# Optimization experiments

Hardware: AMD Instinct MI355X
Metric: run time of the kernel (lower is better)

The kernel has to match this reference:

```python
import math
import jax
import jax.numpy as jnp
from jax import lax
import numpy as np

D_MODEL = 1024
BATCH = 8
SEQ = 2048
DEPTH = 2

HEAD_DIM = 64
N_HEADS = D_MODEL // HEAD_DIM
N_MIXERS = 4
GROUP_HEADS = N_HEADS // N_MIXERS
GROUP_WIDTH = GROUP_HEADS * HEAD_DIM
D_FF = 4 * D_MODEL
NORM_EPS = 1e-6
Q_BLOCK = 128
NEG_INF = -1e30
FORCE = 1e30
TINY = 1e-30
N_BUCKETS = 32
MAX_DISTANCE = 128
N_BIAS_HEADS = 3 * GROUP_HEADS
MOBA_BLOCK = 256
MOBA_TOPK = 3
MOBA_Q_CHUNK = 64
NSA_KV_DIM = HEAD_DIM
CMP_LEN = 32
CMP_STRIDE = 16
CMP_HIDDEN = 256
SLC_LEN = 64
SLC_TOPN = 4
WINDOW = 512
DIFF_HALF = HEAD_DIM // 2
SPLIT_SIZES = ((GROUP_WIDTH,) * 3
               + (GROUP_WIDTH,) * 3
               + (GROUP_WIDTH,)
               + (NSA_KV_DIM,) * 6
               + (3 * GROUP_HEADS,)
               + (GROUP_WIDTH,) * 3)
D_IN = sum(SPLIT_SIZES)


def _rmsnorm(x, g):
    xf = x.astype(jnp.float32)
    y = xf * lax.rsqrt(jnp.mean(xf * xf, axis=-1, keepdims=True) + NORM_EPS)
    return (y * g.astype(jnp.float32)).astype(x.dtype)


def _masked_softmax(logits, mask):
    s = jnp.where(mask, logits, NEG_INF)
    m = jnp.max(s, axis=-1, keepdims=True)
    e = jnp.where(mask, jnp.exp(s - m), 0.0)
    return e / jnp.maximum(jnp.sum(e, axis=-1, keepdims=True), TINY)


def _t5_bucket(dist):
    n = jnp.maximum(dist, 0)
    max_exact = N_BUCKETS // 2
    nf = jnp.maximum(n, 1).astype(jnp.float32)
    large = max_exact + (jnp.log(nf / max_exact) / math.log(MAX_DISTANCE / max_exact)
                         * (N_BUCKETS - max_exact)).astype(jnp.int32)
    large = jnp.minimum(large, N_BUCKETS - 1)
    return jnp.where(n < max_exact, n, large)


def _rel_bias(dist, table):
    return jnp.moveaxis(table[_t5_bucket(dist)], -1, 0).astype(jnp.float32)


def _rel_bias_per_head(dist, table):
    h = table.shape[1]
    h_idx = jnp.arange(h).reshape((1, h) + (1,) * (dist.ndim - 2))
    return table.T[h_idx, _t5_bucket(dist)].astype(jnp.float32)


def _heads(t, n_heads):
    b, s, _ = t.shape
    return t.reshape(b, s, n_heads, -1).transpose(0, 2, 1, 3)


def _merge_heads(t):
    b, h, s, d = t.shape
    return t.transpose(0, 2, 1, 3).reshape(b, s, h * d)


def _q_blocks(t, block):
    b, h, s = t.shape[:3]
    t = t.reshape((b, h, s // block, block) + t.shape[3:])
    return jnp.moveaxis(t, 2, 0)


def _unblock(t):
    t = jnp.moveaxis(t, 0, 2)
    b, h, n, blk = t.shape[:4]
    return t.reshape((b, h, n * blk) + t.shape[4:])


def stick_breaking_attention(q, k, v):
    b, h, s, d = q.shape
    scale = d ** -0.5
    kpos = jnp.arange(s)

    def one_block(args):
        qb, i = args
        qpos = i * Q_BLOCK + jnp.arange(Q_BLOCK)
        z = jnp.einsum('bhqd,bhkd->bhqk', qb, k).astype(jnp.float32) * scale
        mask = kpos[None, :] < qpos[:, None]
        log_keep = jnp.where(mask, -jax.nn.softplus(z), 0.0)
        suffix = lax.cumsum(log_keep, axis=3, reverse=True) - log_keep
        a = jnp.where(mask, jnp.exp(jax.nn.log_sigmoid(z) + suffix), 0.0)
        return jnp.einsum('bhqk,bhkd->bhqd', a.astype(v.dtype), v)

    out = lax.map(one_block, (_q_blocks(q, Q_BLOCK), jnp.arange(s // Q_BLOCK)))
    return _unblock(out)


def moba_attention(q, k, v, table):
    b, h, s, d = q.shape
    scale = d ** -0.5
    n_blk = -(-s // MOBA_BLOCK)
    pad = n_blk * MOBA_BLOCK - s
    k_blk = jnp.pad(k, ((0, 0), (0, 0), (0, pad), (0, 0))).reshape(b, h, n_blk, MOBA_BLOCK, d)
    v_blk = jnp.pad(v, ((0, 0), (0, 0), (0, pad), (0, 0))).reshape(b, h, n_blk, MOBA_BLOCK, d)
    k_mean = jnp.mean(k_blk.astype(jnp.float32), axis=3)
    n_sel = min(MOBA_TOPK, n_blk - 1)
    blk_ids = jnp.arange(n_blk)
    in_blk = jnp.arange(MOBA_BLOCK)
    b_idx = jnp.arange(b)[:, None, None, None]
    h_idx = jnp.arange(h)[None, :, None, None]

    def one_chunk(args):
        qc, i = args
        qpos = i * MOBA_Q_CHUNK + jnp.arange(MOBA_Q_CHUNK)
        own = (i * MOBA_Q_CHUNK) // MOBA_BLOCK
        k_own = lax.dynamic_index_in_dim(k_blk, own, axis=2, keepdims=False)
        v_own = lax.dynamic_index_in_dim(v_blk, own, axis=2, keepdims=False)
        dist_own = qpos[:, None] - (own * MOBA_BLOCK + in_blk)[None, :]
        s_own = (jnp.einsum('bhqd,bhkd->bhqk', qc, k_own).astype(jnp.float32) * scale
                 + _rel_bias(dist_own, table)[None])
        m_own = jnp.broadcast_to(dist_own >= 0, s_own.shape)
        if n_sel == 0:
            p = _masked_softmax(s_own, m_own)
            return jnp.einsum('bhqk,bhkd->bhqd', p.astype(v.dtype), v_own)
        gate = jnp.einsum('bhqd,bhnd->bhqn', qc.astype(jnp.float32), k_mean)
        gate = jnp.where(blk_ids < own, gate, NEG_INF)
        _, sel = lax.top_k(gate, n_sel)
        k_sel = k_blk[b_idx, h_idx, sel]
        v_sel = v_blk[b_idx, h_idx, sel]
        sel_pos = sel[..., None] * MOBA_BLOCK + in_blk
        dist_sel = qpos[:, None, None] - sel_pos
        s_sel = (jnp.einsum('bhqd,bhqnkd->bhqnk', qc, k_sel).astype(jnp.float32) * scale
                 + _rel_bias_per_head(dist_sel, table))
        m_sel = jnp.broadcast_to((sel < own)[..., None], s_sel.shape)
        n_flat = n_sel * MOBA_BLOCK
        s_all = jnp.concatenate([s_sel.reshape(b, h, MOBA_Q_CHUNK, n_flat), s_own], axis=-1)
        m_all = jnp.concatenate([m_sel.reshape(b, h, MOBA_Q_CHUNK, n_flat), m_own], axis=-1)
        p = _masked_softmax(s_all, m_all)
        p_sel = p[..., :n_flat].reshape(s_sel.shape)
        p_own = p[..., n_flat:]
        return (jnp.einsum('bhqnk,bhqnkd->bhqd', p_sel.astype(v.dtype), v_sel)
                + jnp.einsum('bhqk,bhkd->bhqd', p_own.astype(v.dtype), v_own))

    out = lax.map(one_chunk, (_q_blocks(q, MOBA_Q_CHUNK), jnp.arange(s // MOBA_Q_CHUNK)))
    return _unblock(out)


def nsa_attention(q, k_c, v_c, k_s, v_s, k_w, v_w, gates, pos_k, pos_v, wk1, wk2, wv1, wv2, table):
    b, h, s, d = q.shape
    scale = d ** -0.5
    tpos = jnp.arange(s)
    n_cmp = (s - CMP_LEN) // CMP_STRIDE + 1
    cmp_idx = np.arange(n_cmp)[:, None] * CMP_STRIDE + np.arange(CMP_LEN)[None, :]
    cmp_end = jnp.asarray(cmp_idx[:, -1])

    def compress(t, pos, w1, w2):
        blocks = t[:, cmp_idx] + pos
        return jax.nn.gelu(blocks.reshape(b, n_cmp, CMP_LEN * d) @ w1) @ w2

    kc = compress(k_c, pos_k, wk1, wk2)
    vc = compress(v_c, pos_v, wv1, wv2)
    dist_c = tpos[:, None] - cmp_end[None, :]
    s_c = (jnp.einsum('bhtd,bcd->bhtc', q, kc).astype(jnp.float32) * scale
           + _rel_bias(dist_c, table)[None])
    p_c = _masked_softmax(s_c, dist_c >= 0)
    o_cmp = jnp.einsum('bhtc,bcd->bhtd', p_c.astype(vc.dtype), vc)
    n_slc = s // SLC_LEN
    n_top = min(SLC_TOPN, n_slc)
    s_start = np.arange(n_slc) * SLC_LEN
    cover = np.clip(np.minimum(cmp_idx[:, -1][:, None], (s_start + SLC_LEN - 1)[None, :])
                    - np.maximum(cmp_idx[:, 0][:, None], s_start[None, :]) + 1, 0, None) / CMP_LEN
    importance = jnp.einsum('btc,cj->btj', jnp.sum(p_c, axis=1), jnp.asarray(cover, jnp.float32))
    own = tpos // SLC_LEN
    blk = jnp.arange(n_slc)
    imp = jnp.where(blk[None, :] == own[:, None], FORCE,
                    jnp.where(blk[None, :] < own[:, None], importance, NEG_INF))
    _, sel = lax.top_k(imp, n_top)
    n_qb = s // Q_BLOCK
    sel_b = sel.reshape(b, n_qb, Q_BLOCK, n_top).transpose(1, 0, 2, 3)
    ks_blk = k_s.reshape(b, n_slc, SLC_LEN, d)
    vs_blk = v_s.reshape(b, n_slc, SLC_LEN, d)
    kw_pad = jnp.pad(k_w, ((0, 0), (WINDOW, 0), (0, 0)))
    vw_pad = jnp.pad(v_w, ((0, 0), (WINDOW, 0), (0, 0)))
    b_idx = jnp.arange(b)[:, None, None]
    in_slc = jnp.arange(SLC_LEN)
    in_win = jnp.arange(WINDOW + Q_BLOCK)

    def one_block(args):
        qb, selc, i = args
        qpos = i * Q_BLOCK + jnp.arange(Q_BLOCK)
        k_sel = ks_blk[b_idx, selc]
        v_sel = vs_blk[b_idx, selc]
        dist_s = qpos[:, None, None] - (selc[..., None] * SLC_LEN + in_slc)
        s_s = (jnp.einsum('bhqd,bqnkd->bhqnk', qb, k_sel).astype(jnp.float32) * scale
               + jnp.moveaxis(table[_t5_bucket(dist_s)], -1, 1).astype(jnp.float32))
        m_s = jnp.broadcast_to((dist_s >= 0)[:, None], s_s.shape)
        flat = (b, h, Q_BLOCK, n_top * SLC_LEN)
        p_s = _masked_softmax(s_s.reshape(flat), m_s.reshape(flat)).reshape(s_s.shape)
        o_s = jnp.einsum('bhqnk,bqnkd->bhqd', p_s.astype(v_sel.dtype), v_sel)
        kw = lax.dynamic_slice_in_dim(kw_pad, i * Q_BLOCK, WINDOW + Q_BLOCK, axis=1)
        vw = lax.dynamic_slice_in_dim(vw_pad, i * Q_BLOCK, WINDOW + Q_BLOCK, axis=1)
        kpos = i * Q_BLOCK - WINDOW + in_win
        dist_w = qpos[:, None] - kpos[None, :]
        m_w = (dist_w >= 0) & (dist_w < WINDOW) & (kpos[None, :] >= 0)
        s_w = (jnp.einsum('bhqd,bkd->bhqk', qb, kw).astype(jnp.float32) * scale
               + _rel_bias(dist_w, table)[None])
        p_w = _masked_softmax(s_w, m_w)
        o_w = jnp.einsum('bhqk,bkd->bhqd', p_w.astype(vw.dtype), vw)
        return o_s, o_w

    o_slc, o_win = lax.map(one_block, (_q_blocks(q, Q_BLOCK), sel_b, jnp.arange(n_qb)))
    o_slc, o_win = _unblock(o_slc), _unblock(o_win)
    g = jax.nn.sigmoid(gates.astype(jnp.float32)).reshape(b, s, 3, h).transpose(2, 0, 3, 1)[..., None]
    g = g.astype(q.dtype)
    return g[0] * o_cmp + g[1] * o_slc + g[2] * o_win


def diff_attention(q, k, v, lam, table):
    s = q.shape[2]
    scale = q.shape[-1] ** -0.5
    kpos = jnp.arange(s)

    def one_block(args):
        qb, i = args
        qpos = i * Q_BLOCK + jnp.arange(Q_BLOCK)
        dist = qpos[:, None] - kpos[None, :]
        sc = (jnp.einsum('bhqcd,bhkcd->bhcqk', qb, k).astype(jnp.float32) * scale
              + _rel_bias(dist, table)[None, :, None])
        p = _masked_softmax(sc, dist >= 0)
        w = p[:, :, 0] - lam * p[:, :, 1]
        return jnp.einsum('bhqk,bhkd->bhqd', w.astype(v.dtype), v)

    out = lax.map(one_block, (_q_blocks(q, Q_BLOCK), jnp.arange(s // Q_BLOCK)))
# ... rest of the reference not shown
```

## Files before the change

### kernel.hip

```cpp
#include <hip/hip_runtime.h>
#include <hip/hip_cooperative_groups.h>
#include <cstdio>
#include <cstdint>
namespace cg = cooperative_groups;

namespace pg8 {
#define PG8_LAS __attribute__((address_space(3)))
typedef unsigned short bf16_t;
typedef short bf16x8 __attribute__((ext_vector_type(8)));
typedef float f32x4 __attribute__((ext_vector_type(4)));
typedef unsigned u32x4 __attribute__((ext_vector_type(4)));
constexpr int BM = 256, BK = 64, HALF = 128, HTB = HALF * BK * 2  , STAGE_BYTES = 8 * HTB, NXCD = 8, WGM = 8;

__host__ __device__ __forceinline__ int lds_byte(int r, int c) { const int st = (r >> 4) * 2 + (c >> 5), rr = r & 15, cc = c & 31, ob = rr * 64 + cc * 2; return st * 1024 + (ob ^ (((ob >> 9) & 1) << 5)); }
__host__ __device__ __forceinline__ void stage_rc(int b, int& R, int& C) { const int st = b / 1024, sb = b % 1024, swz = sb ^ (((sb >> 9) & 1) << 5); R = (st >> 1) * 16 + swz / 64; C = (st & 1) * 32 + (swz % 64) / 2; }
__host__ __device__ __forceinline__ int perm32(int rho) { const int n = rho >> 4, i = rho & 15; return 8 * (i >> 2) + 4 * n + (i & 3); }

struct Unit { int pm, pn; };
struct Gemm { const bf16_t* A; const bf16_t* Bt; int M, N, K; };

struct StaticOrder {
    int nM, nN, nwg, G, c;
    __host__ __device__ void init(int M, int N, int G_, int c_) { nM = M / BM; nN = N / BM; nwg = nM * nN; G = G_; c = c_; }
    __host__ __device__ bool next(int i, Unit& u) const {
// ... 208 lines not shown
}
__device__ __forceinline__ int t5_bucket(int n) {
    if (n < 16) return n;
    const int large = 16 + (int)(logf((float)n * (1.0f / 16.0f)) / 2.0794415416798357f * 16.0f);
    return large < 31 ? large : 31;
}

constexpr size_t WS_BAR = 0;
#define XB_TMO      128
#define XB_XCNT(j)  (256  + 64 * (j))
#define XB_XSUB(j)  (1280 + 64 * (j))
#define XB_XGEN(j)  (2304 + 64 * (j))
#define XB_TOP      3328
#define XB_TOPGEN   3392
#define XCD_BAR_WORDS 3456
#define XB_SPIN_CAP (1u << 18)

__device__ __forceinline__ unsigned xb_ld(unsigned* p)              { return __hip_atomic_load(p, __ATOMIC_RELAXED, __HIP_MEMORY_SCOPE_AGENT); }
__device__ __forceinline__ unsigned xb_add(unsigned* p, unsigned v) { return __hip_atomic_fetch_add(p, v, __ATOMIC_RELAXED, __HIP_MEMORY_SCOPE_AGENT); }
__device__ __forceinline__ unsigned xb_xcc_id() { return (unsigned)__builtin_amdgcn_s_getreg((3 << 11) | 20) & 0xFu; }
#define XB_SPIN(cond, bar) do { unsigned _sp = 0; while (cond) { __builtin_amdgcn_s_sleep(1); \
    if ((++_sp & 255u) == 0u) { if (xb_ld(&(bar)[XB_TMO])) break; if (_sp > XB_SPIN_CAP) { atomicAdd(&(bar)[XB_TMO], 1u); break; } } } } while (0)

struct XcdBarrier {
    unsigned* bar; unsigned x;
    volatile LAS unsigned* st;
};

__device__ __forceinline__ XcdBarrier xcd_barrier_post(unsigned* bar, volatile LAS unsigned* st) {
    XcdBarrier b; b.bar = bar; b.x = xb_xcc_id(); b.st = st;
    if (threadIdx.x == 0) (void)xb_add(&bar[XB_XCNT(b.x)], 1u);
    return b;
}
__device__ __forceinline__ void xcd_barrier_complete(unsigned* bar, unsigned x, unsigned& nloc, unsigned& nx) {
    const unsigned G = gridDim.x * gridDim.y * gridDim.z;
    unsigned sum, cnt, mine, sp = 0u;
    for (;;) {
        sum = 0u; cnt = 0u; mine = 0u;
#pragma unroll
        for (unsigned j = 0; j < 16; ++j) { const unsigned c = xb_ld(&bar[XB_XCNT(j)]); sum += c; cnt += (c > 0u) ? 1u : 0u; mine = (j == x) ? c : mine; }
        if (sum == G) break;
        __builtin_amdgcn_s_sleep(1);
        if ((++sp & 255u) == 0u) { if (xb_ld(&bar[XB_TMO])) break; if (sp > XB_SPIN_CAP) { atomicAdd(&bar[XB_TMO], 1u); break; } }
    }
    nloc = mine > 0u ? mine : 1u; nx = cnt > 0u ? cnt : 1u;
}

__device__ __forceinline__ void xcd_barrier(const XcdBarrier& b) {
    asm volatile("s_waitcnt vmcnt(0)" ::: "memory");
    __syncthreads();
    if (threadIdx.x == 0) {
        unsigned* bar = b.bar;
        __builtin_amdgcn_s_waitcnt(0);
        unsigned nloc = b.st[0], nx = b.st[1];
        if (nloc == 0u) { xcd_barrier_complete(bar, b.x, nloc, nx); b.st[0] = nloc; b.st[1] = nx; }
        const unsigned old = xb_add(&bar[XB_XSUB(b.x)], 1u);
        const unsigned gen = old / nloc;
        if (old + 1u == (gen + 1u) * nloc) {
            __builtin_amdgcn_fence(__ATOMIC_RELEASE, "agent");
            asm volatile("s_waitcnt vmcnt(0)" ::: "memory");
            const unsigned og = xb_add(&bar[XB_TOP], 1u);
            const unsigned tg = og / nx;
            if (og + 1u == (tg + 1u) * nx) xb_add(&bar[XB_TOPGEN], 1u);
            else XB_SPIN(xb_ld(&bar[XB_TOPGEN]) == tg, bar);
            __builtin_amdgcn_fence(__ATOMIC_ACQUIRE, "agent");
            xb_add(&bar[XB_XGEN(b.x)], 1u);
            asm volatile("s_waitcnt vmcnt(0)" ::: "memory");
        } else {
            XB_SPIN(xb_ld(&bar[XB_XGEN(b.x)]) == gen, bar);
            __builtin_amdgcn_fence(__ATOMIC_ACQUIRE, "agent");
            asm volatile("s_waitcnt vmcnt(0)" ::: "memory");
        }
    }
    __syncthreads();
}

__device__ __forceinline__ float unit_cost(int id) { const int type = id >> 8, idx = id & 255;
    if (type == 0) return 5.6f * (float)((idx >> 5) + 1) + 1.0f;
    if (type == 1) { const int own = idx >> 3; return 5.0f + (float)(own + 1) + (float)(own + 1 < 9 ? own + 1 : 9); }
    if (type == 2) return 4.0f * (float)((idx >> 5) + 1) + 1.5f;
    return 9.0f; }
__device__ __forceinline__ int win_dest(int n) { return n < 2176 ? n : (n < 2188 ? 2944 + (n - 2176) : n - 12); }
template <bool MAP> __device__ __forceinline__ void transpose_item(const float* W, const float* g, bf16_t* WT, int K, int N, int kb, int nb, LAS float* scr, int lane) {
    const int k0 = kb * 64, n0 = nb * 32, nn = lane & 31; const bool inb = n0 + nn < N;
#pragma unroll 8
    for (int i = 0; i < 32; ++i) { const int kk = 2 * i + (lane >> 5); float v = inb ? W[(size_t)(k0 + kk) * N + n0 + nn] : 0.f; if (g) v *= g[k0 + kk]; scr[kk * 33 + nn] = v; }
    asm volatile("s_waitcnt lgkmcnt(0)" ::: "memory");
    const int c = lane & 7;
#pragma unroll
    for (int j = 0; j < 4; ++j) { const int n = (lane >> 3) + 8 * j; const LAS float* s = scr + (8 * c) * 33 + n;
        u32x4 o; o.x = pk2(s[0], s[33]); o.y = pk2(s[2 * 33], s[3 * 33]); o.z = pk2(s[4 * 33], s[5 * 33]); o.w = pk2(s[6 * 33], s[7 * 33]);
        if (n0 + n < N) { const int dest = MAP ? win_dest(n0 + n) : (n0 + n); *(u32x4*)(WT + (size_t)dest * K + k0 + 8 * c) = o; } }
    asm volatile("s_waitcnt lgkmcnt(0)" ::: "memory");
}

template <int NC> __device__ __forceinline__ float dotq(const float* q, const bf16_t* row) {
    const uint4* p = (const uint4*)row; float a = 0.f;
#pragma unroll
    for (int c = 0; c < NC; ++c) { const uint4 w = p[c];
        a = fmaf(q[8 * c + 0], bflo(w.x), a); a = fmaf(q[8 * c + 1], bfhi(w.x), a); a = fmaf(q[8 * c + 2], bflo(w.y), a); a = fmaf(q[8 * c + 3], bfhi(w.y), a);
        a = fmaf(q[8 * c + 4], bflo(w.z), a); a = fmaf(q[8 * c + 5], bfhi(w.z), a); a = fmaf(q[8 * c + 6], bflo(w.w), a); a = fmaf(q[8 * c + 7], bfhi(w.w), a); }
    return a;
}
__device__ __forceinline__ void axpy64(float* o, float p, const bf16_t* row) {
    const uint4* v = (const uint4*)row;
#pragma unroll
    for (int c = 0; c < 8; ++c) { const uint4 w = v[c];
        o[8 * c + 0] = fmaf(p, bflo(w.x), o[8 * c + 0]); o[8 * c + 1] = fmaf(p, bfhi(w.x), o[8 * c + 1]); o[8 * c + 2] = fmaf(p, bflo(w.y), o[8 * c + 2]); o[8 * c + 3] = fmaf(p, bfhi(w.y), o[8 * c + 3]);
        o[8 * c + 4] = fmaf(p, bflo(w.z), o[8 * c + 4]); o[8 * c + 5] = fmaf(p, bfhi(w.z), o[8 * c + 5]); o[8 * c + 6] = fmaf(p, bflo(w.w), o[8 * c + 6]); o[8 * c + 7] = fmaf(p, bfhi(w.w), o[8 * c + 7]); }
}
__device__ __forceinline__ void loadq64(float* q, const bf16_t* row) {
    const uint4* p = (const uint4*)row;
#pragma unroll
    for (int c = 0; c < 8; ++c) { const uint4 w = p[c]; q[8 * c + 0] = bflo(w.x); q[8 * c + 1] = bfhi(w.x); q[8 * c + 2] = bflo(w.y); q[8 * c + 3] = bfhi(w.y);
        q[8 * c + 4] = bflo(w.z); q[8 * c + 5] = bfhi(w.z); q[8 * c + 6] = bflo(w.w); q[8 * c + 7] = bfhi(w.w); }
}
__device__ __forceinline__ void store64_bf16(bf16_t* dst, const float* o, float sc) {
#pragma unroll
    for (int c = 0; c < 8; ++c) { u32x4 w; w.x = pk2(o[8 * c] * sc, o[8 * c + 1] * sc); w.y = pk2(o[8 * c + 2] * sc, o[8 * c + 3] * sc); w.z = pk2(o[8 * c + 4] * sc, o[8 * c + 5] * sc); w.w = pk2(o[8 * c + 6] * sc, o[8 * c + 7] * sc);
        *(u32x4*)(dst + 8 * c) = w; }
}
__device__ __forceinline__ int opq_tid() { int t = threadIdx.x; asm volatile("" : "+v"(t)); return t; }
template <class T> __device__ __forceinline__ T* opq(T* p) { asm volatile("" : "+s"(p)); return p; }
__device__ __forceinline__ float gelu_tanh(float x) { const float u = 0.7978845608028654f * (x + 0.044715f * x * x * x); return 0.5f * x * (1.0f + tanhf(u)); }
__device__ __forceinline__ int imin(int a, int b) { return a < b ? a : b; }
__device__ __forceinline__ int imax(int a, int b) { return a > b ? a : b; }

__device__ __forceinline__ void naive_sb(const bf16_t* proj, bf16_t* mixed, int b, int h, int t0, int lane) {
    const int t = t0 + lane; const size_t row = (size_t)b * SEQ + t;
    float q[64], o[64];
    loadq64(q, proj + row * LDP + C_SBQ + h * 64);
#pragma unroll
    for (int i = 0; i < 64; ++i) o[i] = 0.f;
    float R = 0.f;
    const bf16_t* kb = proj + (size_t)b * SEQ * LDP + C_SBK + h * 64; const bf16_t* vb = proj + (size_t)b * SEQ * LDP + C_SBV + h * 64;
    for (int s = t0 + 62; s >= 0; --s) {
        const bool act = s < t;
        const float z = dotq<8>(q, kb + (size_t)s * LDP) * 0.125f;
        const float sp = fmaxf(z, 0.f) + log1pf(expf(-fabsf(z)));
        const float a = act ? expf((z - sp) + R) : 0.f;
        if (act) R -= sp;
        axpy64(o, a, vb + (size_t)s * LDP);
        if (__all(R < -104.f)) break;
    }
    store64_bf16(mixed + row * DM + 0 + h * 64, o, 1.f);
}

__device__ __forceinline__ void naive_moba(const bf16_t* proj, const float* kmean, const float* bt, bf16_t* mixed, int b, int h, int t0, int lane) {
    const int t = t0 + lane; const size_t row = (size_t)b * SEQ + t; const int own = t0 >> 8;
    float q[64], o[64];
    loadq64(q, proj + row * LDP + C_MBQ + h * 64);
    unsigned sel = 0u;
    { float g[8];
#pragma unroll
      for (int n = 0; n < 8; ++n) { const float* km = kmean + ((size_t)(b * 4 + h) * 8 + n) * 64; float a = 0.f;
#pragma unroll
          for (int d = 0; d < 64; ++d) a = fmaf(q[d], km[d], a);
          g[n] = a; }
      for (int r = 0; r < 3; ++r) { int best = -1; float bv = -3.0e38f;
#pragma unroll
          for (int n = 0; n < 8; ++n) if (n < own && !((sel >> n) & 1u) && g[n] > bv) { bv = g[n]; best = n; }
          if (best >= 0) sel |= 1u << best; } }
    const bf16_t* kb = proj + (size_t)b * SEQ * LDP + C_MBK + h * 64; const bf16_t* vb = proj + (size_t)b * SEQ * LDP + C_MBV + h * 64;
    const float* btab = bt + (0 + h) * 128;
    float m = NEG_BIG;
    for (int n = 0; n <= own; ++n) {
        const bool mine = (n == own) || ((sel >> n) & 1u);
        if (!__any(mine)) continue;
        const int s1 = (n == own) ? t0 + 63 : n * 256 + 255;
// ... 537 lines not shown
      const int sr = tid >> 4, r = imin(tile * 32 + sr, 8 * N_CMP - 1), rb = r / N_CMP, rc = r % N_CMP, lq = (tid & 15) >> 2, dq = (tid & 3) * 16;
      const bf16_t* src = proj + ((size_t)rb * SEQ + 16 * rc + lq) * LDP + col0 + dq;
#pragma unroll 2
      for (int ch = 0; ch < 8; ++ch) {
          const u32x4 x0 = *(const u32x4*)(src + (size_t)(4 * ch) * LDP), x1 = *(const u32x4*)(src + (size_t)(4 * ch) * LDP + 8);
          const float* pp = pos + (4 * ch + lq) * 64 + dq; const f32x4 q0 = *(const f32x4*)pp, q1 = *(const f32x4*)(pp + 4), q2 = *(const f32x4*)(pp + 8), q3 = *(const f32x4*)(pp + 12);
          u32x4 y0, y1;
          y0.x = pk2(bflo(x0.x) + q0[0], bfhi(x0.x) + q0[1]); y0.y = pk2(bflo(x0.y) + q0[2], bfhi(x0.y) + q0[3]); y0.z = pk2(bflo(x0.z) + q1[0], bfhi(x0.z) + q1[1]); y0.w = pk2(bflo(x0.w) + q1[2], bfhi(x0.w) + q1[3]);
          y1.x = pk2(bflo(x1.x) + q2[0], bfhi(x1.x) + q2[1]); y1.y = pk2(bflo(x1.y) + q2[2], bfhi(x1.y) + q2[3]); y1.z = pk2(bflo(x1.z) + q3[0], bfhi(x1.z) + q3[1]); y1.w = pk2(bflo(x1.w) + q3[2], bfhi(x1.w) + q3[3]);
          LAS unsigned char* d = lds + sr * CA_STR + ((4 * ch + lq) * 64 + dq) * 2; *(LAS u32x4*)d = y0; *(LAS u32x4*)(d + 16) = y1; } }
    __syncthreads();
    f32x16 acc;
#pragma unroll
    for (int i = 0; i < 16; ++i) acc[i] = 0.f;
    { const LAS unsigned char* ap = lds + (lane & 31) * CA_STR + hi * 16; const bf16_t* bsrc = w1t + (size_t)(wave * 32 + (lane & 31)) * 2048 + hi * 8;
#pragma unroll 16
      for (int ks = 0; ks < 128; ++ks) { const bf16x8 af = *(const LAS bf16x8*)(ap + ks * 32); const bf16x8 bfr = *(const bf16x8*)(bsrc + ks * 16); acc = MFMA32(af, bfr, acc); } }
    __syncthreads();
    { const int n = wave * 32 + (lane & 31);
#pragma unroll
      for (int i = 0; i < 16; ++i) *(LAS bf16_t*)(lds + crow(i, hi) * CH_STR + n * 2) = (bf16_t)f2bf(gelu_tanh(acc[i])); }
    __syncthreads();
    if (wave < 2) {
        f32x16 o2;
#pragma unroll
        for (int i = 0; i < 16; ++i) o2[i] = 0.f;
        const LAS unsigned char* ap = lds + (lane & 31) * CH_STR + hi * 16; const bf16_t* b2p = w2t + (size_t)(wave * 32 + (lane & 31)) * 256 + hi * 8;
#pragma unroll
        for (int ks = 0; ks < 16; ++ks) { const bf16x8 af = *(const LAS bf16x8*)(ap + ks * 32); const bf16x8 bfr = *(const bf16x8*)(b2p + ks * 16); o2 = MFMA32(af, bfr, o2); }
        const int n = wave * 32 + (lane & 31);
#pragma unroll
        for (int i = 0; i < 16; ++i) { const int rr = tile * 32 + crow(i, hi); if (rr < 8 * N_CMP) outp[((size_t)(rr / N_CMP) * 128 + rr % N_CMP) * 64 + n] = (bf16_t)f2bf(o2[i]); }
    }
    __syncthreads();
}
__device__ __forceinline__ void kmean_item(const bf16_t* proj, float* kmean, int item, int lane) {
    const int n = item & 7, bh = item >> 3, b = bh >> 2, h = bh & 3;
    const bf16_t* kb = proj + ((size_t)b * SEQ + n * 256 + (lane >> 3)) * LDP + C_MBK + h * 64 + (lane & 7) * 8;
    float a[8];
#pragma unroll
    for (int i = 0; i < 8; ++i) a[i] = 0.f;
#pragma unroll 8
    for (int i = 0; i < 32; ++i) { const u32x4 w = *(const u32x4*)(kb + (size_t)(8 * i) * LDP);
        a[0] += bflo(w.x); a[1] += bfhi(w.x); a[2] += bflo(w.y); a[3] += bfhi(w.y); a[4] += bflo(w.z); a[5] += bfhi(w.z); a[6] += bflo(w.w); a[7] += bfhi(w.w); }
#pragma unroll
    for (int i = 0; i < 8; ++i) { a[i] += __shfl_xor(a[i], 8); a[i] += __shfl_xor(a[i], 16); a[i] += __shfl_xor(a[i], 32); }
    if (lane < 8) { float* o = kmean + (size_t)item * 64 + lane * 8;
        *(f32x4*)o = (f32x4){a[0], a[1], a[2], a[3]} * (1.0f / 256.0f); *(f32x4*)(o + 4) = (f32x4){a[4], a[5], a[6], a[7]} * (1.0f / 256.0f); }
}
}

__device__ __forceinline__ void prep_kmean(const bf16_t* proj, float* kmean, LAS float* scr, int item, int tid) {
    const int n = item & 7, bh = item >> 3, b = bh >> 2, h = bh & 3, d = tid & 63, part = tid >> 6;
    const bf16_t* kb = proj + ((size_t)b * SEQ + n * 256 + part * 32) * LDP + C_MBK + h * 64 + d;
    float a = 0.f;
    for (int i = 0; i < 32; ++i) a += __uint_as_float((unsigned)kb[(size_t)i * LDP] << 16);
    scr[part * 64 + d] = a;
    __syncthreads();
    if (tid < 64) { float s = 0.f;
#pragma unroll
        for (int p = 0; p < 8; ++p) s += scr[p * 64 + tid];
        kmean[(size_t)item * 64 + tid] = s * (1.0f / 256.0f); }
    __syncthreads();
}
__device__ __forceinline__ void prep_compress_naive(const bf16_t* proj, const float* pos, const float* w1, const float* w2, bf16_t* outp, int col0, LAS float* scr, int b, int c, int tid) {
    LAS float* a = scr;
    LAS float* part = scr + 2048;
    LAS float* hid = scr + 2560;
    for (int i = tid; i < 2048; i += 512) { const int l = i >> 6, d = i & 63;
        a[i] = __uint_as_float((unsigned)proj[((size_t)b * SEQ + 16 * c + l) * LDP + col0 + d] << 16) + pos[i]; }
    __syncthreads();
    { const int j = tid & 255, kh = tid >> 8; float s = 0.f; const float* w = w1 + (size_t)kh * 1024 * 256 + j; const LAS float* ap = a + kh * 1024;
      for (int k = 0; k < 1024; ++k) s = fmaf(ap[k], w[(size_t)k * 256], s);
      part[kh * 256 + j] = s; }
    __syncthreads();
    if (tid < 256) hid[tid] = gelu_tanh(part[tid] + part[256 + tid]);
    __syncthreads();
    if (tid < 64) { float s = 0.f;
        for (int j = 0; j < 256; ++j) s = fmaf(hid[j], w2[j * 64 + tid], s);
        outp[((size_t)b * 128 + c) * 64 + tid] = (bf16_t)f2bf(s); }
    __syncthreads();
}

__global__ void __launch_bounds__(512, 2) hybrid_fwd(Args args) {
    extern __shared__ __attribute__((aligned(16))) unsigned char lds_raw[];
    cg::grid_group grid = cg::this_grid();
    LAS unsigned char* lds = (LAS unsigned char*)lds_raw;
    volatile LAS unsigned* xb_st = (volatile LAS unsigned*)(lds + LDS_BYTES - 16);
    if (threadIdx.x < 2) xb_st[threadIdx.x] = 0u;
    __syncthreads();
    if (threadIdx.x == 0) (void)xb_add(&((unsigned*)(opq(args.ws) + WS_BAR))[XB_XCNT(xb_xcc_id())], 1u);
#define XBAR() do { XcdBarrier xb_; xb_.bar = (unsigned*)(opq(args.ws) + WS_BAR); xb_.x = xb_xcc_id(); xb_.st = xb_st; xcd_barrier(xb_); } while (0)

    {
        const int tid = opq_tid(), lane = tid & 63, wave = __builtin_amdgcn_readfirstlane(tid >> 6), G = gridDim.x, bid = blockIdx.x, gw = bid * 8 + wave, NGW = G * 8;
        unsigned char* ws = opq(args.ws);
        float* rowss = (float*)(ws + WS_ROWSS); float* bt = (float*)(ws + WS_BIAS); bf16_t* xb = (bf16_t*)(ws + WS_XB);
        const float* x_in = args.in[0]; const float* rel_bias = args.in[15];
        for (int i = bid * 512 + tid; i < 4 * M_TOK; i += G * 512) rowss[M_TOK + i] = 0.f;
        for (int i = bid * 512 + tid; i < 12 * 128; i += G * 512) { const int col = i >> 7, d = i & 127; bt[i] = rel_bias[t5_bucket(d) * 12 + col]; }
        if (bid == 0 && wave < DEPTH) { const float* lv = args.in[13] + wave * 128; float a = 0.f, c2 = 0.f;
            if (lane < 32) { a = lv[lane] * lv[32 + lane]; c2 = lv[64 + lane] * lv[96 + lane]; }
            a = wave_sum(a); c2 = wave_sum(c2);
            if (lane == 0) ((float*)(ws + WS_LAM))[wave] = expf(a) - expf(c2) + (0.8f - 0.6f * expf(-0.3f * (float)wave)); }
        LAS float* scr = (LAS float*)lds + wave * (64 * 33);
        constexpr int T_IN = 16 * 93, T_OUT = 16 * 32, T_UP = 16 * 128, T_DOWN = 64 * 32, T_C1 = 32 * 8, T_C2 = 4 * 2, T_LAYER = T_IN + T_OUT + T_UP + T_DOWN + 2 * T_C1 + 2 * T_C2;
        for (int it = gw; it < DEPTH * T_LAYER; it += NGW) {
            const int layer = it / T_LAYER; int r = it % T_LAYER;
            if (r < T_IN) { transpose_item<true>(args.in[1] + (size_t)layer * DM * D_IN, args.in[5] + layer * DM, (bf16_t*)(ws + WS_WIN) + (size_t)layer * LDP * DM, DM, D_IN, r / 93, r % 93, scr, lane); continue; } r -= T_IN;
            if (r < T_OUT) { transpose_item<false>(args.in[2] + (size_t)layer * DM * DM, nullptr, (bf16_t*)(ws + WS_WOUT) + (size_t)layer * DM * DM, DM, DM, r / 32, r % 32, scr, lane); continue; } r -= T_OUT;
            if (r < T_UP) { transpose_item<false>(args.in[3] + (size_t)layer * DM * DFF, args.in[6] + layer * DM, (bf16_t*)(ws + WS_WUP) + (size_t)layer * DFF * DM, DM, DFF, r / 128, r % 128, scr, lane); continue; } r -= T_UP;
            if (r < T_DOWN) { transpose_item<false>(args.in[4] + (size_t)layer * DFF * DM, nullptr, (bf16_t*)(ws + WS_WDOWN) + (size_t)layer * DM * DFF, DFF, DM, r / 32, r % 32, scr, lane); continue; } r -= T_DOWN;
            if (r < 2 * T_C1) { const int kv = r / T_C1; r %= T_C1; transpose_item<false>(args.in[kv ? 11 : 9] + (size_t)layer * 2048 * 256, nullptr, (bf16_t*)(ws + WS_CW1) + (size_t)(layer * 2 + kv) * 256 * 2048, 2048, 256, r / 8, r % 8, scr, lane); continue; } r -= 2 * T_C1;
            { const int kv = r / T_C2; r %= T_C2; transpose_item<false>(args.in[kv ? 12 : 10] + (size_t)layer * 256 * 64, nullptr, (bf16_t*)(ws + WS_CW2) + (size_t)(layer * 2 + kv) * 64 * 256, 256, 64, r / 2, r % 2, scr, lane); }
        }
        for (int m = gw; m < M_TOK; m += NGW) {
            const f32x4* xr = (const f32x4*)(x_in + (size_t)m * DM) + lane; f32x4 v[4]; float s = 0.f;
#pragma unroll
            for (int j = 0; j < 4; ++j) { v[j] = xr[64 * j]; s += (v[j].x * v[j].x + v[j].y * v[j].y) + (v[j].z * v[j].z + v[j].w * v[j].w); }
            s = wave_sum(s); if (lane == 0) rowss[m] = s;
            unsigned long long* o8 = (unsigned long long*)(xb + (size_t)m * DM) + lane;
#pragma unroll
            for (int j = 0; j < 4; ++j) o8[64 * j] = (unsigned long long)pk2(v[j].x, v[j].y) | ((unsigned long long)pk2(v[j].z, v[j].w) << 32);
        }
    }
    if (args.ws == nullptr) grid.sync();
    XBAR();

    for (int layer = 0; layer < DEPTH; ++layer) {
#ifndef NO_P1
        { unsigned char* ws = opq(args.ws); const int G = gridDim.x, bid = blockIdx.x;
          pg8::Gemm g{(const bf16_t*)(ws + WS_XB), (const bf16_t*)(ws + WS_WIN) + (size_t)layer * LDP * DM, M_TOK, LDP, DM}; pg8::StaticOrder S; S.init(M_TOK, LDP, G, bid);
          pg8::EpiScale<0> E{(bf16_t*)(ws + WS_PROJ), LDP, (const float*)(ws + WS_ROWSS) + (size_t)(2 * layer) * M_TOK, 1.0f / DM};
          pg8::gemm_phase<pg8::EpiScale<0>, pg8::StaticOrder, true, true>(lds, g, S, E); }
#endif
        XBAR();
#ifndef NO_P3
        { unsigned char* ws = opq(args.ws); const int tid = opq_tid(), lane = tid & 63, wave = __builtin_amdgcn_readfirstlane(tid >> 6), G = gridDim.x, bid = blockIdx.x, gw = bid * 8 + wave, NGW = G * 8;
          const bf16_t* proj = (const bf16_t*)(ws + WS_PROJ); bf16_t* mixed = (bf16_t*)(ws + WS_MIXED); const float* bt = (const float*)(ws + WS_BIAS);
          const float lambda_init = 0.8f - 0.6f * expf(-0.3f * (float)layer);
          const float lam = ((const float*)(ws + WS_LAM))[layer];
#ifndef NO_NAIVE
          { const int tid_n = opq_tid(), lane_n = tid_n & 63; LAS float* imp = (LAS float*)lds + tid_n;
            for (int wi = gw; wi < 4096; wi += NGW) {
              const int mixer = wi & 3, r = wi >> 2, tb = 31 - (r & 31), bh = r >> 5, b = bh >> 2, h = bh & 3, t0 = tb * 64;
#ifdef NAIVE_SB
              if (mixer == 0) naive_sb(proj, mixed, b, h, t0, lane_n);
#endif
#ifdef NAIVE_MOBA
              if (mixer == 1) naive_moba(proj, (const float*)(ws + WS_KMEAN), bt, mixed, b, h, t0, lane_n);
#endif
#ifdef NAIVE_NSA
              if (mixer == 2) naive_nsa(proj, (const bf16_t*)(ws + WS_KC), (const bf16_t*)(ws + WS_VC), bt, (float*)(ws + WS_NSATMP), mixed, imp, b, h, t0, lane_n);
#endif
#ifdef NAIVE_DIFF
              if (mixer == 3) naive_diff(proj, bt, args.in[14] + layer * 64, lam, 1.0f - lambda_init, mixed, b, h, t0, lane_n);
#endif
            } }
#endif
          __syncthreads();
#define FILL_BIAS_TABLES() do { for (int i_ = tid; i_ < 12 * at::BEXT; i_ += 512) { const int col_ = i_ / at::BEXT, d_ = i_ % at::BEXT - 64; const float bv_ = bt[col_ * 128 + imin(imax(d_, 0), 127)] * at::LOG2E, bfar_ = bt[col_ * 128 + 127] * at::LOG2E; \
              ((LAS float*)(lds + at::L_BIAS))[i_] = bv_; ((LAS float*)(lds + at::L_BIAS))[12 * at::BEXT + i_] = (bv_ - bfar_) / ((col_ < 8 ? 0.125f : 0.17677669529663687f) * at::LOG2E); } } while (0)
          FILL_BIAS_TABLES();
          __syncthreads();
          { unsigned* qhead = (unsigned*)(ws + WS_QCTR) + layer * 64; unsigned* prep_done = (unsigned*)(ws + WS_QCTR) + 128 + layer * 64;
            volatile LAS int* slotp = (volatile LAS int*)(lds + LDS_BYTES - 32);
            bool prep_seen = false;
            for (;;) {
                if (tid == 0) *slotp = (int)atomicAdd(qhead, 1u);
                __syncthreads();
                const int s = *slotp;
                __syncthreads();
                if (s >= 1120) break;
                if (s < 96) {
                    if (s < 64) { const int kv = s >> 5, tile = s & 31;
                        if (tile == 0) ((bf16_t*)(ws + (kv ? WS_VC : WS_KC)))[((tid >> 6) * 128 + 127) * 64 + (tid & 63)] = 0;
                        at::compress_unit(proj, kv ? C_NVC : C_NKC, args.in[kv ? 8 : 7] + layer * 2048, (const bf16_t*)(ws + WS_CW1) + (size_t)(layer * 2 + kv) * 256 * 2048,
                                          (const bf16_t*)(ws + WS_CW2) + (size_t)(layer * 2 + kv) * 64 * 256, (bf16_t*)(ws + (kv ? WS_VC : WS_KC)), lds, tile); }
                    else at::kmean_item(proj, (float*)(ws + WS_KMEAN), (s - 64) * 8 + wave, lane);
                    if (s < 64) FILL_BIAS_TABLES();
                    asm volatile("s_waitcnt vmcnt(0)" ::: "memory");
                    __syncthreads();
                    if (tid == 0) { __builtin_amdgcn_fence(__ATOMIC_RELEASE, "agent"); asm volatile("s_waitcnt vmcnt(0)" ::: "memory"); __hip_atomic_fetch_add(prep_done, 1u, __ATOMIC_RELAXED, __HIP_MEMORY_SCOPE_AGENT); }
                    continue;
                }
                if (s < 352) { const int i = s - 96; at::diff_unit(proj, args.in[14] + layer * 64, lam, 1.0f - lambda_init, mixed, lds, (i & 31) >> 2, i & 3, 7 - (i >> 5)); continue; }
                if (s >= 864) { const int i = s - 864; at::sb_unit(proj, mixed, lds, (i & 31) >> 2, i & 3, 7 - (i >> 5)); continue; }
                if (!prep_seen) {
                    if (tid == 0) { while (__hip_atomic_load(prep_done, __ATOMIC_RELAXED, __HIP_MEMORY_SCOPE_AGENT) < 96u) __builtin_amdgcn_s_sleep(8);
                                    __builtin_amdgcn_fence(__ATOMIC_ACQUIRE, "agent"); asm volatile("s_waitcnt vmcnt(0)" ::: "memory"); }
                    __syncthreads(); prep_seen = true; }
                { const int r = (s - 352) >> 6, w = (s - 352) & 63, i = w & 31;
                  if (w < 32) at::nsa_unit(proj, (const bf16_t*)(ws + WS_KC), (const bf16_t*)(ws + WS_VC), mixed, lds, i & 7, 31 - 4 * r - (i >> 3));
                  else at::moba_unit(proj, (const float*)(ws + WS_KMEAN), mixed, lds, i >> 2, i & 3, 7 - r); }
            } }
          }
#endif
        XBAR();
#ifndef NO_P4
        { unsigned char* ws = opq(args.ws); const int G = gridDim.x, bid = blockIdx.x; float* xres = opq(args.out);
          pg8::Gemm g{(const bf16_t*)(ws + WS_MIXED), (const bf16_t*)(ws + WS_WOUT) + (size_t)layer * DM * DM, M_TOK, DM, DM}; pg8::StaticOrder S; S.init(M_TOK, DM, G, bid);
          pg8::EpiResidual E{layer == 0 ? args.in[0] : (const float*)xres, xres, (bf16_t*)(ws + WS_XB), (float*)(ws + WS_ROWSS) + (size_t)(2 * layer + 1) * M_TOK, DM};
          pg8::gemm_phase<pg8::EpiResidual, pg8::StaticOrder, true, true>(lds, g, S, E); }
#endif
        XBAR();
#ifndef NO_P5
        { unsigned char* ws = opq(args.ws); const int G = gridDim.x, bid = blockIdx.x;
          pg8::Gemm g{(const bf16_t*)(ws + WS_XB), (const bf16_t*)(ws + WS_WUP) + (size_t)layer * DFF * DM, M_TOK, DFF, DM}; pg8::StaticOrder S; S.init(M_TOK, DFF, G, bid);
          pg8::EpiScale<1> E{(bf16_t*)(ws + WS_PROJ), DFF, (const float*)(ws + WS_ROWSS) + (size_t)(2 * layer + 1) * M_TOK, 1.0f / DM};
          pg8::gemm_phase<pg8::EpiScale<1>, pg8::StaticOrder, true, true>(lds, g, S, E); }
#endif
        XBAR();
#ifndef NO_P6
        { unsigned char* ws = opq(args.ws); const int G = gridDim.x, bid = blockIdx.x; float* xres = opq(args.out);
          pg8::Gemm g{(const bf16_t*)(ws + WS_PROJ), (const bf16_t*)(ws + WS_WDOWN) + (size_t)layer * DM * DFF, M_TOK, DM, DFF}; pg8::StaticOrder S; S.init(M_TOK, DM, G, bid);
          pg8::EpiResidual E{xres, xres, (bf16_t*)(ws + WS_XB), (float*)(ws + WS_ROWSS) + (size_t)(2 * layer + 2) * M_TOK, DM};
          pg8::gemm_phase<pg8::EpiResidual, pg8::StaticOrder, true, true>(lds, g, S, E); }
#endif
        XBAR();
    }
    { const int tid = opq_tid(), lane = tid & 63, wave = __builtin_amdgcn_readfirstlane(tid >> 6), gw = blockIdx.x * 8 + wave, NGW = gridDim.x * 8;
      float* xres = opq(args.out); const float* final_norm = args.in[16];
      for (int m = gw; m < M_TOK; m += NGW) {
        f32x4* xr = (f32x4*)(xres + (size_t)m * DM) + lane; const f32x4* gr = (const f32x4*)final_norm + lane; f32x4 v[4]; float s = 0.f;
#pragma unroll
        for (int j = 0; j < 4; ++j) { v[j] = xr[64 * j]; s += (v[j].x * v[j].x + v[j].y * v[j].y) + (v[j].z * v[j].z + v[j].w * v[j].w); }
        const float rs = 1.0f / sqrtf(wave_sum(s) * (1.0f / DM) + 1e-6f);
#pragma unroll
        for (int j = 0; j < 4; ++j) xr[64 * j] = v[j] * rs * gr[64 * j];
      } }
}

extern "C" void kernel_launch(void* const* d_in, const int* in_sizes, int n_in, void* d_out, int out_size, void* d_ws, size_t ws_size, hipStream_t stream) {
    static int grid = 0;
    if (grid == 0) {
        int dev = 0, cus = 0, per_cu = 0;
        if (n_in != 17 || out_size != M_TOK * DM || ws_size < WS_END) { fprintf(stderr, "kernel_launch: unexpected shapes (n_in %d out %d ws %zu)\n", n_in, out_size, ws_size); grid = -1; return; }
        (void)hipGetDevice(&dev); (void)hipDeviceGetAttribute(&cus, hipDeviceAttributeMultiprocessorCount, dev);
        if (hipFuncSetAttribute((const void*)hybrid_fwd, hipFuncAttributeMaxDynamicSharedMemorySize, LDS_BYTES) != hipSuccess) { fprintf(stderr, "kernel_launch: hipFuncSetAttribute failed\n"); grid = -1; return; }
        if (hipOccupancyMaxActiveBlocksPerMultiprocessor(&per_cu, (const void*)hybrid_fwd, 512, LDS_BYTES) != hipSuccess || per_cu < 1) { fprintf(stderr, "kernel_launch: occupancy query gave %d\n", per_cu); grid = -1; return; }
        grid = cus * per_cu;
    }
    if (grid < 0) return;
    if (hipMemsetAsync((char*)d_ws + WS_BAR, 0, 16384, stream) != hipSuccess) { fprintf(stderr, "kernel_launch: hipMemsetAsync failed\n"); return; }
    Args a{};
    for (int i = 0; i < 17; ++i) a.in[i] = (const float*)d_in[i];
    a.out = (float*)d_out; a.ws = (unsigned char*)d_ws;
    void* kargs[] = {&a};
    hipError_t e = hipLaunchCooperativeKernel((const void*)hybrid_fwd, dim3(grid), dim3(512), kargs, LDS_BYTES, stream);
    if (e != hipSuccess) fprintf(stderr, "cooperative launch failed: %s (grid %d)\n", hipGetErrorString(e), grid);
}
```

Baseline: 1.409 ms.

## Vectorise weight transpose loads and reorder conversion work into early/late phases

The fp32-to-bf16 weight transpose now reads float4 vectors per lane and applies the norm scale while storing to LDS, replacing scalar strided loads. The conversion work list is reordered so layer-0 input projection and compress weights come first and the remaining weights form a late group, with constants lifted to file scope (N_CONV_UNITS suggests later deferral). It also recomputes thread ids locally in the prep path. The aim is higher load bandwidth in the setup phase and less critical-path conversion, at the cost of more registers for the eight vector loads.

```diff
diff --git a/kernel.hip b/kernel.hip
--- a/kernel.hip
+++ b/kernel.hip
@@ -314,9 +314,13 @@
     return 9.0f; }
 __device__ __forceinline__ int win_dest(int n) { return n < 2176 ? n : (n < 2188 ? 2944 + (n - 2176) : n - 12); }
 template <bool MAP> __device__ __forceinline__ void transpose_item(const float* W, const float* g, bf16_t* WT, int K, int N, int kb, int nb, LAS float* scr, int lane) {
-    const int k0 = kb * 64, n0 = nb * 32, nn = lane & 31; const bool inb = n0 + nn < N;
-#pragma unroll 8
-    for (int i = 0; i < 32; ++i) { const int kk = 2 * i + (lane >> 5); float v = inb ? W[(size_t)(k0 + kk) * N + n0 + nn] : 0.f; if (g) v *= g[k0 + kk]; scr[kk * 33 + nn] = v; }
+    const int k0 = kb * 64, n0 = nb * 32, n4 = (lane & 7) * 4, kq = lane >> 3; const bool inb = n0 + n4 < N;
+    f32x4 v[8];
+#pragma unroll
+    for (int i = 0; i < 8; ++i) v[i] = inb ? *(const f32x4*)(W + (size_t)(k0 + kq + 8 * i) * N + n0 + n4) : (f32x4){0.f, 0.f, 0.f, 0.f};
+#pragma unroll
+    for (int i = 0; i < 8; ++i) { const int kk = kq + 8 * i; const float gs = g ? g[k0 + kk] : 1.0f; LAS float* d = scr + kk * 33 + n4;
+        d[0] = v[i][0] * gs; d[1] = v[i][1] * gs; d[2] = v[i][2] * gs; d[3] = v[i][3] * gs; }
     asm volatile("s_waitcnt lgkmcnt(0)" ::: "memory");
     const int c = lane & 7;
 #pragma unroll
@@ -1020,6 +1024,22 @@
     __syncthreads();
 }
 
+constexpr int T_IN = 16 * 93, T_OUT = 16 * 32, T_UP = 16 * 128, T_DOWN = 64 * 32, T_C1 = 32 * 8, T_C2 = 4 * 2, T_CMP = 2 * T_C1 + 2 * T_C2;
+constexpr int N_CONV_EARLY = T_IN + 2 * T_CMP, N_CONV_LATE = T_IN + 2 * (T_OUT + T_UP + T_DOWN), N_CONV = N_CONV_EARLY + N_CONV_LATE, N_CONV_UNITS = (N_CONV_LATE + 63) / 64;
+__device__ __forceinline__ void convert_item(const Args& args, unsigned char* ws, int it, LAS float* scr, int lane) {
+    int r = it, layer = 0;
+    if (r < T_IN) { transpose_item<true>(args.in[1], args.in[5], (bf16_t*)(ws + WS_WIN), DM, D_IN, r / 93, r % 93, scr, lane); return; } r -= T_IN;
+    if (r < 2 * T_CMP) { layer = r / T_CMP; r %= T_CMP;
+        if (r < 2 * T_C1) { const int kv = r / T_C1; r %= T_C1; transpose_item<false>(args.in[kv ? 11 : 9] + (size_t)layer * 2048 * 256, nullptr, (bf16_t*)(ws + WS_CW1) + (size_t)(layer * 2 + kv) * 256 * 2048, 2048, 256, r / 8, r % 8, scr, lane); return; } r -= 2 * T_C1;
+        { const int kv = r / T_C2; r %= T_C2; transpose_item<false>(args.in[kv ? 12 : 10] + (size_t)layer * 256 * 64, nullptr, (bf16_t*)(ws + WS_CW2) + (size_t)(layer * 2 + kv) * 64 * 256, 256, 64, r / 2, r % 2, scr, lane); return; } }
+    r -= 2 * T_CMP;
+    if (r >= T_OUT + T_UP + T_DOWN) { r -= T_OUT + T_UP + T_DOWN; layer = 1;
+        if (r < T_IN) { transpose_item<true>(args.in[1] + (size_t)DM * D_IN, args.in[5] + DM, (bf16_t*)(ws + WS_WIN) + (size_t)LDP * DM, DM, D_IN, r / 93, r % 93, scr, lane); return; } r -= T_IN; }
+    if (r < T_OUT) { transpose_item<false>(args.in[2] + (size_t)layer * DM * DM, nullptr, (bf16_t*)(ws + WS_WOUT) + (size_t)layer * DM * DM, DM, DM, r / 32, r % 32, scr, lane); return; } r -= T_OUT;
+    if (r < T_UP) { transpose_item<false>(args.in[3] + (size_t)layer * DM * DFF, args.in[6] + layer * DM, (bf16_t*)(ws + WS_WUP) + (size_t)layer * DFF * DM, DM, DFF, r / 128, r % 128, scr, lane); return; } r -= T_UP;
+    transpose_item<false>(args.in[4] + (size_t)layer * DFF * DM, nullptr, (bf16_t*)(ws + WS_WDOWN) + (size_t)layer * DM * DFF, DFF, DM, r / 32, r % 32, scr, lane);
+}
+
 __global__ void __launch_bounds__(512, 2) hybrid_fwd(Args args) {
     extern __shared__ __attribute__((aligned(16))) unsigned char lds_raw[];
     cg::grid_group grid = cg::this_grid();
@@ -1042,16 +1062,7 @@
             a = wave_sum(a); c2 = wave_sum(c2);
             if (lane == 0) ((float*)(ws + WS_LAM))[wave] = expf(a) - expf(c2) + (0.8f - 0.6f * expf(-0.3f * (float)wave)); }
         LAS float* scr = (LAS float*)lds + wave * (64 * 33);
-        constexpr int T_IN = 16 * 93, T_OUT = 16 * 32, T_UP = 16 * 128, T_DOWN = 64 * 32, T_C1 = 32 * 8, T_C2 = 4 * 2, T_LAYER = T_IN + T_OUT + T_UP + T_DOWN + 2 * T_C1 + 2 * T_C2;
-        for (int it = gw; it < DEPTH * T_LAYER; it += NGW) {
-            const int layer = it / T_LAYER; int r = it % T_LAYER;
-            if (r < T_IN) { transpose_item<true>(args.in[1] + (size_t)layer * DM * D_IN, args.in[5] + layer * DM, (bf16_t*)(ws + WS_WIN) + (size_t)layer * LDP * DM, DM, D_IN, r / 93, r % 93, scr, lane); continue; } r -= T_IN;
-            if (r < T_OUT) { transpose_item<false>(args.in[2] + (size_t)layer * DM * DM, nullptr, (bf16_t*)(ws + WS_WOUT) + (size_t)layer * DM * DM, DM, DM, r / 32, r % 32, scr, lane); continue; } r -= T_OUT;
-            if (r < T_UP) { transpose_item<false>(args.in[3] + (size_t)layer * DM * DFF, args.in[6] + layer * DM, (bf16_t*)(ws + WS_WUP) + (size_t)layer * DFF * DM, DM, DFF, r / 128, r % 128, scr, lane); continue; } r -= T_UP;
-            if (r < T_DOWN) { transpose_item<false>(args.in[4] + (size_t)layer * DFF * DM, nullptr, (bf16_t*)(ws + WS_WDOWN) + (size_t)layer * DM * DFF, DFF, DM, r / 32, r % 32, scr, lane); continue; } r -= T_DOWN;
-            if (r < 2 * T_C1) { const int kv = r / T_C1; r %= T_C1; transpose_item<false>(args.in[kv ? 11 : 9] + (size_t)layer * 2048 * 256, nullptr, (bf16_t*)(ws + WS_CW1) + (size_t)(layer * 2 + kv) * 256 * 2048, 2048, 256, r / 8, r % 8, scr, lane); continue; } r -= 2 * T_C1;
-            { const int kv = r / T_C2; r %= T_C2; transpose_item<false>(args.in[kv ? 12 : 10] + (size_t)layer * 256 * 64, nullptr, (bf16_t*)(ws + WS_CW2) + (size_t)(layer * 2 + kv) * 64 * 256, 256, 64, r / 2, r % 2, scr, lane); }
-        }
+        for (int it = gw; it < N_CONV; it += NGW) convert_item(args, ws, it, scr, lane);
         for (int m = gw; m < M_TOK; m += NGW) {
             const f32x4* xr = (const f32x4*)(x_in + (size_t)m * DM) + lane; f32x4 v[4]; float s = 0.f;
 #pragma unroll
@@ -1111,11 +1122,12 @@
                 __syncthreads();
                 if (s >= 1120) break;
                 if (s < 96) {
+                    const int tid_p = opq_tid();
                     if (s < 64) { const int kv = s >> 5, tile = s & 31;
-                        if (tile == 0) ((bf16_t*)(ws + (kv ? WS_VC : WS_KC)))[((tid >> 6) * 128 + 127) * 64 + (tid & 63)] = 0;
+                        if (tile == 0) ((bf16_t*)(ws + (kv ? WS_VC : WS_KC)))[((tid_p >> 6) * 128 + 127) * 64 + (tid_p & 63)] = 0;
                         at::compress_unit(proj, kv ? C_NVC : C_NKC, args.in[kv ? 8 : 7] + layer * 2048, (const bf16_t*)(ws + WS_CW1) + (size_t)(layer * 2 + kv) * 256 * 2048,
                                           (const bf16_t*)(ws + WS_CW2) + (size_t)(layer * 2 + kv) * 64 * 256, (bf16_t*)(ws + (kv ? WS_VC : WS_KC)), lds, tile); }
-                    else at::kmean_item(proj, (float*)(ws + WS_KMEAN), (s - 64) * 8 + wave, lane);
+                    else at::kmean_item(proj, (float*)(ws + WS_KMEAN), (s - 64) * 8 + __builtin_amdgcn_readfirstlane(tid_p >> 6), tid_p & 63);
                     if (s < 64) FILL_BIAS_TABLES();
                     asm volatile("s_waitcnt vmcnt(0)" ::: "memory");
                     __syncthreads();
```

After: 1.364 ms. 3.2% less time.
